# Kernel optimization log

Measured on AMD Instinct MI355X. Metric: run time of the kernel, lower is better.

Reference implementation:

```python
import math
import jax, jax.numpy as jnp
from jax import lax
import numpy as np

D_MODEL = 2048
BATCH = 4
SEQ = 2048
DEPTH = 2

MIX_W = 1024
CONV_W = 3
CONV_CH = MIX_W
S5_CH = MIX_W
S5_GROUP = 16
S5_GROUPS = S5_CH // S5_GROUP
S5_STATE = 64
SB_HEADS = 8
SB_BLOCK = 128
GLA_HEADS = 4
GLA_DK = MIX_W // 2 // GLA_HEADS
GLA_DV = MIX_W // GLA_HEADS
GLA_RANK = 16
GLA_TAU = 16.0
GLA_CHUNK = 16
D_FF = ((-(-8 * D_MODEL // 3)) + 255) // 256 * 256
DEEPNORM_ALPHA = (2.0 * DEPTH) ** 0.25
DEEPNORM_BETA = (8.0 * DEPTH) ** -0.25
IN_SPLITS = (CONV_CH, CONV_CH, CONV_CH,
             S5_CH,
             MIX_W, MIX_W, MIX_W,
             GLA_HEADS * GLA_DK, GLA_HEADS * GLA_DK,
             GLA_HEADS * GLA_DV, GLA_HEADS * GLA_DV,
             GLA_RANK,
             D_MODEL, D_MODEL, D_MODEL, D_MODEL)
IN_WIDTH = sum(IN_SPLITS)


def _layer_norm(x, eps=1e-5):
    x32 = x.astype(jnp.float32)
    mu = jnp.mean(x32, axis=-1, keepdims=True)
    var = jnp.mean(jnp.square(x32 - mu), axis=-1, keepdims=True)
    return ((x32 - mu) * lax.rsqrt(var + eps)).astype(x.dtype)


def _short_conv(b_gate, c_gate, x_in, conv_w):
    h = c_gate * x_in
    y = lax.conv_general_dilated(h, conv_w[:, None, :].astype(h.dtype), (1,), [(CONV_W - 1, 0)],
                                 dimension_numbers=('NWC', 'WIO', 'NWC'),
                                 feature_group_count=h.shape[-1])
    return b_gate * y


def _s5(u, lam_re, lam_im, b_re, b_im, c_re, c_im, d_skip, log_dt):
    f32 = jnp.float32
    bsz, seq, _ = u.shape
    u32 = u.astype(f32)
    ug = u32.reshape(bsz, seq, S5_GROUPS, S5_GROUP)
    lr, li = lam_re.astype(f32), lam_im.astype(f32)
    dt = jnp.exp(log_dt.astype(f32))[:, None]
    mag = jnp.exp(lr * dt)
    ang = li * dt
    ab_re, ab_im = mag * jnp.cos(ang), mag * jnp.sin(ang)
    den = lr * lr + li * li
    nr, ni = ab_re - 1.0, ab_im
    f_re = (nr * lr + ni * li) / den
    f_im = (ni * lr - nr * li) / den
    br, bi = b_re.astype(f32), b_im.astype(f32)
    bb_re = f_re[..., None] * br - f_im[..., None] * bi
    bb_im = f_re[..., None] * bi + f_im[..., None] * br
    xr = jnp.einsum('blgh,gph->blgp', ug, bb_re)
    xi = jnp.einsum('blgh,gph->blgp', ug, bb_im)
    a_re = jnp.broadcast_to(ab_re, xr.shape)
    a_im = jnp.broadcast_to(ab_im, xr.shape)

    def combine(e1, e2):
        a1r, a1i, b1r, b1i = e1
        a2r, a2i, b2r, b2i = e2
        return (a1r * a2r - a1i * a2i,
                a1r * a2i + a1i * a2r,
                a2r * b1r - a2i * b1i + b2r,
                a2r * b1i + a2i * b1r + b2i)

    _, _, sr, si = lax.associative_scan(combine, (a_re, a_im, xr, xi), axis=1)
    y = (jnp.einsum('blgp,ghp->blgh', sr, c_re.astype(f32))
         - jnp.einsum('blgp,ghp->blgh', si, c_im.astype(f32)))
    y = y.reshape(bsz, seq, S5_CH) + d_skip.astype(f32) * u32
    return y.astype(u.dtype)


def _stick_breaking(q, k, v):
    bsz, seq, nh, dh = q.shape
    q = q * dh ** -0.5
    outs = []
    for i in range(seq // SB_BLOCK):
        t0 = i * SB_BLOCK
        kv_len = t0 + SB_BLOCK
        q_blk = q[:, t0:kv_len]
        k_blk, v_blk = k[:, :kv_len], v[:, :kv_len]
        z = jnp.einsum('bthd,bshd->bhts', q_blk, k_blk).astype(jnp.float32)
        t_pos = t0 + jnp.arange(SB_BLOCK)[:, None]
        s_pos = jnp.arange(kv_len)[None, :]
        mask = s_pos < t_pos
        log_beta = jax.nn.log_sigmoid(z)
        log_1m = jnp.where(mask, jax.nn.log_sigmoid(-z), 0.0)
        tail = lax.cumsum(log_1m, axis=3, reverse=True) - log_1m
        w = jnp.where(mask, jnp.exp(log_beta + tail), 0.0)
        outs.append(jnp.einsum('bhts,bshd->bthd', w.astype(v.dtype), v_blk))
    return jnp.concatenate(outs, axis=1)


def _gla_chunked(q, k, v, log_a):
    f32 = jnp.float32
    bsz, seq, nh, dk = q.shape
    dv = v.shape[-1]
    n = seq // GLA_CHUNK

    def chunks(t):
        return t.astype(f32).reshape(bsz, n, GLA_CHUNK, nh, t.shape[-1]).transpose(0, 3, 1, 2, 4)

    qc = chunks(q) * dk ** -0.5
    kc, vc, la = chunks(k), chunks(v), chunks(log_a)
    b = jnp.cumsum(la, axis=3)
    causal = jnp.tril(jnp.ones((GLA_CHUNK, GLA_CHUNK), bool))
    diff = b[:, :, :, :, None, :] - b[:, :, :, None, :, :]
    decay = jnp.exp(jnp.where(causal[:, :, None], diff, -jnp.inf))
    scores = jnp.einsum('bhntk,bhnsk,bhntsk->bhnts', qc, kc, decay)
    o_intra = jnp.einsum('bhnts,bhnsv->bhntv', scores, vc)
    b_end = b[:, :, :, -1:, :]
    q_dec = qc * jnp.exp(b)
    k_dec = kc * jnp.exp(b_end - b)
    a_end = jnp.exp(b_end[:, :, :, 0, :])

    def step(state, inp):
        q_n, k_n, v_n, a_n = inp
        o_n = jnp.einsum('bhtk,bhkv->bhtv', q_n, state)
        state = a_n[..., None] * state + jnp.einsum('bhsk,bhsv->bhkv', k_n, v_n)
        return state, o_n

    xs = (jnp.moveaxis(q_dec, 2, 0), jnp.moveaxis(k_dec, 2, 0),
          jnp.moveaxis(vc, 2, 0), jnp.moveaxis(a_end, 2, 0))
    s0 = jnp.zeros((bsz, nh, dk, dv), f32)
    _, o_inter = lax.scan(step, s0, xs)
    o = o_intra + jnp.moveaxis(o_inter, 0, 2)
    return o.transpose(0, 2, 3, 1, 4).reshape(bsz, seq, nh, dv).astype(q.dtype)


def _hybrid_mixer(h, w_in, conv_w, w_conv_out, lam_re, lam_im, b_re, b_im, c_re, c_im, d_skip,
                  log_dt, w_s5_val, w_s5_gate, w_sb_out, gla_w_gate, gla_b_gate, gla_norm_g,
                  w_gla_out, w_o):
    bsz, seq, _ = h.shape
    proj = h @ w_in
    split_at = np.cumsum(IN_SPLITS)[:-1].tolist()
    (cv_b, cv_c, cv_x, s5_u, sb_q, sb_k, sb_v, gl_q, gl_k, gl_v, gl_r, gl_lr,
     g_conv, g_s5, g_sb, g_gla) = jnp.split(proj, split_at, axis=-1)

    def heads(t, nh):
        return t.reshape(bsz, seq, nh, -1)

    y_conv = _short_conv(cv_b, cv_c, cv_x, conv_w) @ w_conv_out
    s = jax.nn.gelu(_s5(s5_u, lam_re, lam_im, b_re, b_im, c_re, c_im, d_skip, log_dt))
    y_s5 = (s @ w_s5_val) * jax.nn.sigmoid(s @ w_s5_gate)
    o_sb = _stick_breaking(heads(sb_q, SB_HEADS), heads(sb_k, SB_HEADS), heads(sb_v, SB_HEADS))
    y_sb = o_sb.reshape(bsz, seq, MIX_W) @ w_sb_out
    log_a = jax.nn.log_sigmoid((gl_lr @ gla_w_gate + gla_b_gate).astype(jnp.float32)) / GLA_TAU
    o_gla = _gla_chunked(heads(gl_q, GLA_HEADS), heads(gl_k, GLA_HEADS), heads(gl_v, GLA_HEADS),
                         log_a.reshape(bsz, seq, GLA_HEADS, GLA_DK))
    o_gla = _layer_norm(o_gla) * gla_norm_g.reshape(GLA_HEADS, GLA_DV)
    y_gla = (o_gla.reshape(bsz, seq, MIX_W) * jax.nn.silu(gl_r)) @ w_gla_out
    merged = (jax.nn.sigmoid(g_conv) * y_conv + jax.nn.sigmoid(g_s5) * y_s5
              + jax.nn.sigmoid(g_sb) * y_sb + jax.nn.sigmoid(g_gla) * y_gla)
    return merged @ w_o


def setup_inputs(seed: int = 0) -> dict:
    key = jax.random.key(seed)
    ks = jax.random.split(key, 32)
    f32 = jnp.float32

    def nrm(i, shape, scale):
        return jax.random.normal(ks[i], shape, f32) * scale

    L, D = DEPTH, D_MODEL
    G, P, H = S5_GROUPS, S5_STATE, S5_GROUP
    return {
        'x': nrm(0, (BATCH, SEQ, D), 1.0),
        'c': nrm(1, (BATCH, D), 1.0),
        'ada_w': nrm(2, (L, D, 6 * D), 0.5 * D ** -0.5),
        'ada_b': nrm(3, (L, 6 * D), 0.02),
        'w_in': nrm(4, (L, D, IN_WIDTH), D ** -0.5),
        'conv_w': nrm(5, (L, CONV_W, CONV_CH), CONV_W ** -0.5),
        'w_conv_out': nrm(6, (L, CONV_CH, D), CONV_CH ** -0.5),
        's5_lam_re': -0.5 + nrm(7, (L, G, P), 0.01),
        's5_lam_im': jnp.pi * jnp.arange(P, dtype=f32) + nrm(8, (L, G, P), 0.01),
        's5_b_re': nrm(9, (L, G, P, H), (2 * H) ** -0.5),
        's5_b_im': nrm(10, (L, G, P, H), (2 * H) ** -0.5),
        's5_c_re': nrm(11, (L, G, H, P), P ** -0.5),
        's5_c_im': nrm(12, (L, G, H, P), P ** -0.5),
        's5_d': nrm(13, (L, S5_CH), 1.0),
        's5_log_dt': jax.random.uniform(ks[14], (L, G), f32, math.log(1e-3), math.log(1e-1)),
        'w_s5_val': nrm(15, (L, S5_CH, D), S5_CH ** -0.5),
        'w_s5_gate': nrm(16, (L, S5_CH, D), S5_CH ** -0.5),
        'w_sb_out': nrm(17, (L, MIX_W, D), MIX_W ** -0.5),
        'gla_w_gate': nrm(18, (L, GLA_RANK, GLA_HEADS * GLA_DK), GLA_RANK ** -0.5),
        'gla_b_gate': nrm(19, (L, GLA_HEADS * GLA_DK), 0.1),
        'gla_norm_g': 1.0 + nrm(20, (L, GLA_HEADS * GLA_DV), 0.02),
        'w_gla_out': nrm(21, (L, MIX_W, D), MIX_W ** -0.5),
        'w_o': nrm(22, (L, D, D), DEEPNORM_BETA * D ** -0.5),
        'ln1_g': 1.0 + nrm(23, (L, D), 0.02),
        'ln1_b': nrm(24, (L, D), 0.02),
        'ffn_w_gate': nrm(25, (L, D, D_FF), D ** -0.5),
        'ffn_w_up': nrm(26, (L, D, D_FF), D ** -0.5),
        'ffn_w_down': nrm(27, (L, D_FF, D), DEEPNORM_BETA * D_FF ** -0.5),
        'ln2_g': 1.0 + nrm(28, (L, D), 0.02),
        'ln2_b': nrm(29, (L, D), 0.02),
    }


def reference(x, c, ada_w, ada_b, w_in, conv_w, w_conv_out, s5_lam_re, s5_lam_im, s5_b_re, s5_b_im,
              s5_c_re, s5_c_im, s5_d, s5_log_dt, w_s5_val, w_s5_gate, w_sb_out, gla_w_gate,
              gla_b_gate, gla_norm_g, w_gla_out, w_o, ln1_g, ln1_b, ffn_w_gate, ffn_w_up,
              ffn_w_down, ln2_g, ln2_b):
    for l in range(DEPTH):
        mod = jax.nn.silu(c) @ ada_w[l] + ada_b[l]
        sh1, sc1, gt1, sh2, sc2, gt2 = [m[:, None, :] for m in jnp.split(mod, 6, axis=-1)]
        h = _layer_norm(x) * (1.0 + sc1) + sh1
        mix = _hybrid_mixer(h, w_in[l], conv_w[l], w_conv_out[l], s5_lam_re[l], s5_lam_im[l],
                            s5_b_re[l], s5_b_im[l], s5_c_re[l], s5_c_im[l], s5_d[l], s5_log_dt[l],
                            w_s5_val[l], w_s5_gate[l], w_sb_out[l], gla_w_gate[l], gla_b_gate[l],
                            gla_norm_g[l], w_gla_out[l], w_o[l])
        x = _layer_norm(DEEPNORM_ALPHA * x + gt1 * mix) * ln1_g[l] + ln1_b[l]
        h = _layer_norm(x) * (1.0 + sc2) + sh2
        ff = (jax.nn.silu(h @ ffn_w_gate[l]) * (h @ ffn_w_up[l])) @ ffn_w_down[l]
        x = _layer_norm(DEEPNORM_ALPHA * x + gt2 * ff) * ln2_g[l] + ln2_b[l]
    return x
```

## Files before the change

### kernel.hip

```cpp
#include <hip/hip_runtime.h>
#include <hip/hip_cooperative_groups.h>
#include <cstdio>
#include <cstdint>
namespace cg = cooperative_groups;

#define LAS __attribute__((address_space(3)))
typedef unsigned short bf16_t;
typedef short bf16x8 __attribute__((ext_vector_type(8)));
typedef short s16x4 __attribute__((ext_vector_type(4)));
typedef float f32x4 __attribute__((ext_vector_type(4)));
typedef unsigned u32x4 __attribute__((ext_vector_type(4)));
typedef unsigned u32x2 __attribute__((ext_vector_type(2)));

constexpr int DM = 2048, NB = 4, SEQ = 2048, MTOK = NB * SEQ, NPROJ = 18688, NIN = 18448, DFF = 5632, NGU = 2 * DFF;
constexpr int C_CVB = 0, C_CVC = 1024, C_CVX = 2048, C_S5U = 3072, C_SBQ = 4096, C_SBK = 5120, C_SBV = 6144, C_GLQ = 7168,
              C_GLK = 7680, C_GLV = 8192, C_GLR = 9216, C_GCONV = 10240, C_GS5 = 12288, C_GSB = 14336, C_GGLA = 16384, C_GLLR = 18432;
constexpr int BR_CONV = 0, BR_S5 = 1024, BR_SB = 2048, BR_GLA = 3072, NBR = 4096;
constexpr float ALPHA = 1.41421356237f;
constexpr float QSCALE = 0.08838834764831845f;

constexpr size_t MiB = 1u << 20;
constexpr size_t W_LAYER = 167 * MiB;
constexpr size_t WO_WIN = 0, WO_WBR = 73 * MiB, WO_WO = 93 * MiB, WO_WGU = 101 * MiB, WO_WD = 145 * MiB;
constexpr size_t WS_W = 0;
constexpr size_t WS_S5M = 334 * MiB;
constexpr size_t S5_LAYER = 17 * MiB, S5O_MROW = 0, S5O_MIN = 12 * MiB, S5O_A16 = 16 * MiB;
constexpr size_t WS_MOD = 368 * MiB;
constexpr size_t WS_H = 369 * MiB;
constexpr size_t WS_PROJ = 401 * MiB;
constexpr size_t WS_ACT = WS_PROJ;
constexpr size_t WS_BR = 693 * MiB;
constexpr size_t WS_Y = 757 * MiB;
constexpr size_t WS_MB = 821 * MiB;
constexpr size_t WS_X1 = 853 * MiB;
constexpr size_t WS_SLOC = 917 * MiB;
constexpr size_t WS_SPREV = 933 * MiB;
constexpr size_t WS_BCUM = 941 * MiB;
constexpr size_t WS_AEND = 957 * MiB;
constexpr size_t WS_LCT = 958 * MiB;
constexpr size_t WS_SNT = 1022 * MiB;
constexpr size_t WS_CTL = 1054 * MiB;
constexpr size_t CTL_BYTES = 16384;
constexpr size_t WS_END = 1055 * MiB;

constexpr int LDS_BYTES = 147456;

__device__ __forceinline__ float bf2f(unsigned u) { return __builtin_bit_cast(float, u << 16); }
__device__ __forceinline__ unsigned f2bf(float f) { unsigned u = __builtin_bit_cast(unsigned, f); return (u + 0x7fffu + ((u >> 16) & 1u)) >> 16; }
__device__ __forceinline__ unsigned pk2(float lo, float hi) { return f2bf(lo) | (f2bf(hi) << 16); }
__device__ __forceinline__ float lo16(unsigned w) { return __builtin_bit_cast(float, w << 16); }
__device__ __forceinline__ float hi16(unsigned w) { return __builtin_bit_cast(float, w & 0xffff0000u); }
__device__ __forceinline__ float sigm(float x) { return 1.f / (1.f + __expf(-x)); }
__device__ __forceinline__ float siluf_(float x) { return x / (1.f + __expf(-x)); }
// ... 4 lines not shown
    for (int o = 1; o < 64; o <<= 1) v += __shfl_xor(v, o);
    return v;
}
#define MFMA16(a, b, c) __builtin_amdgcn_mfma_f32_16x16x32_bf16((a), (b), (c), 0, 0, 0)

namespace pg8 {
constexpr int BM = 256, BK = 64, HALF = 128, HTB = HALF * BK * 2, NXCD = 8, WGM = 8;
__host__ __device__ __forceinline__ int lds_byte(int r, int c) { const int st = (r >> 4) * 2 + (c >> 5), rr = r & 15, cc = c & 31, ob = rr * 64 + cc * 2; return st * 1024 + (ob ^ (((ob >> 9) & 1) << 5)); }
__host__ __device__ __forceinline__ void stage_rc(int b, int& R, int& C) { const int st = b / 1024, sb = b % 1024, swz = sb ^ (((sb >> 9) & 1) << 5); R = (st >> 1) * 16 + swz / 64; C = (st & 1) * 32 + (swz % 64) / 2; }
__host__ __device__ __forceinline__ int perm32(int rho) { const int n = rho >> 4, i = rho & 15; return 8 * (i >> 2) + 4 * n + (i & 3); }

struct Unit { int pm, pn, acol, mode; };
struct Gemm { const bf16_t* A; const bf16_t* Bt; int lda, ldb, K; };

struct StaticOrder {
    int nM, nN, nwg, G, c;
    __device__ void init(int M, int N, int G_, int c_) { nM = M / BM; nN = N / BM; nwg = nM * nN; G = G_; c = c_; }
    __device__ bool next(int i, Unit& u) const {
        const long L = (long)i * G + c; if (L >= nwg) return false;
        int wgid = (int)L; { const int q = nwg / NXCD, r = nwg % NXCD, xcd = wgid % NXCD, off = wgid / NXCD; wgid = (xcd < r ? xcd * (q + 1) : r * (q + 1) + (xcd - r) * q) + off; }
        const int nig = WGM * nN, gid = wgid / nig, fm = gid * WGM, gsz = (nM - fm) < WGM ? (nM - fm) : WGM;
        u.pm = fm + ((wgid % nig) % gsz); u.pn = (wgid % nig) / gsz; u.acol = 0; u.mode = 0; return true;
    }
};
struct BranchOrder {
    int G, c;
    __device__ bool next(int i, Unit& u) const {
        const int L = (i / 5) * G + c; if (L >= 256) return false;
        const int sub = i % 5, pn8 = L & 7; u.pm = L >> 3;
        if (sub == 0) { u.pn = pn8; u.acol = BR_CONV; u.mode = 0; }
        else if (sub == 1) { u.pn = 8 + pn8; u.acol = BR_SB; u.mode = 1; }
        else if (sub == 2) { u.pn = 16 + pn8; u.acol = BR_GLA; u.mode = 2; }
        else { u.pn = 24 + 2 * pn8 + (sub - 3); u.acol = BR_S5; u.mode = 3; }
        return true;
    }
};

template <class Epi, class Sched>
__device__ __forceinline__ void gemm_phase(LAS unsigned char* lds, const Gemm g, const Sched& S, const Epi& E, int tid) {
    const int wid = __builtin_amdgcn_readfirstlane(tid >> 6), lane = tid & 63, wr = wid >> 2, wc = wid & 3, fr = lane & 15, fq = lane >> 4;
    const int K = g.K, nt = K / BK;
    unsigned voffA[2], voffB[2];
#pragma unroll
// ... 106 lines not shown
#pragma unroll
                    for (int i = 0; i < 4; ++i) r[n * 4 + i] = siluf_(acc[ai][0][m][n][i]) * acc[ai][1][m][n][i];
                u32x4 w; w.x = pk2(r[0], r[1]); w.y = pk2(r[2], r[3]); w.z = pk2(r[4], r[5]); w.w = pk2(r[6], r[7]);
                *(u32x4*)rowp = w; }
    }
};
struct EpiResid {
    const float* X; const float* gate; float* Y;
    __device__ __forceinline__ void operator()(const f32x4 (&acc)[2][2][4][2], const Unit& u, int wr, int wc, int fr, int fq) const {
        const int row0 = u.pm * BM + wr * 64 + fr, col0 = u.pn * BM + wc * 32 + 8 * fq;
        const float* gp = gate + (size_t)(u.pm >> 3) * 12288 + col0;
#pragma unroll
        for (int bj = 0; bj < 2; ++bj) {
            const f32x4 g0 = *(const f32x4*)(gp + bj * HALF), g1 = *(const f32x4*)(gp + bj * HALF + 4);
#pragma unroll
            for (int ai = 0; ai < 2; ++ai)
#pragma unroll
                for (int m = 0; m < 4; ++m) { const size_t off = (size_t)(row0 + ai * HALF + m * 16) * DM + col0 + bj * HALF;
                    const f32x4 x0 = *(const f32x4*)(X + off), x1 = *(const f32x4*)(X + off + 4);
                    *(f32x4*)(Y + off) = x0 * ALPHA + g0 * acc[ai][bj][m][0];
                    *(f32x4*)(Y + off + 4) = x1 * ALPHA + g1 * acc[ai][bj][m][1]; }
        }
    }
};
struct EpiBranch {
    const bf16_t* P; float* MG; bf16_t* MBF;
    __device__ __forceinline__ void operator()(const f32x4 (&acc)[2][2][4][2], const Unit& u, int wr, int wc, int fr, int fq) const {
        const int row0 = u.pm * BM + wr * 64 + fr;
        if (u.mode < 3) {
            const int col0 = u.pn * BM - u.mode * 2048 + wc * 32 + 8 * fq;
            const int gcol = (u.mode == 0 ? C_GCONV : (u.mode == 1 ? C_GSB : C_GGLA));
#pragma unroll
            for (int ai = 0; ai < 2; ++ai)
#pragma unroll
                for (int m = 0; m < 4; ++m) { const int row = row0 + ai * HALF + m * 16;
#pragma unroll
                    for (int bj = 0; bj < 2; ++bj) { const int c = col0 + bj * HALF;
                        const u32x4 gw = *(const u32x4*)(P + (size_t)row * NPROJ + gcol + c);
                        f32x4 r0, r1;
                        r0[0] = sigm(lo16(gw.x)) * acc[ai][bj][m][0][0]; r0[1] = sigm(hi16(gw.x)) * acc[ai][bj][m][0][1];
                        r0[2] = sigm(lo16(gw.y)) * acc[ai][bj][m][0][2]; r0[3] = sigm(hi16(gw.y)) * acc[ai][bj][m][0][3];
                        r1[0] = sigm(lo16(gw.z)) * acc[ai][bj][m][1][0]; r1[1] = sigm(hi16(gw.z)) * acc[ai][bj][m][1][1];
                        r1[2] = sigm(lo16(gw.w)) * acc[ai][bj][m][1][2]; r1[3] = sigm(hi16(gw.w)) * acc[ai][bj][m][1][3];
                        float* mp = MG + (size_t)row * DM + c;
                        if (u.mode != 0) { r0 += *(const f32x4*)mp; r1 += *(const f32x4*)(mp + 4); }
                        *(f32x4*)mp = r0; *(f32x4*)(mp + 4) = r1; } }
        } else {
            const int col0 = (u.pn - 24) * HALF + wc * 32 + 8 * fq;
#pragma unroll
            for (int ai = 0; ai < 2; ++ai)
#pragma unroll
                for (int m = 0; m < 4; ++m) { const int row = row0 + ai * HALF + m * 16;
                    const u32x4 gw = *(const u32x4*)(P + (size_t)row * NPROJ + C_GS5 + col0);
                    const float* mp = MG + (size_t)row * DM + col0;
                    const f32x4 m0 = *(const f32x4*)mp, m1 = *(const f32x4*)(mp + 4);
                    float r[8];
                    r[0] = m0[0] + sigm(lo16(gw.x)) * acc[ai][0][m][0][0] * sigm(acc[ai][1][m][0][0]);
                    r[1] = m0[1] + sigm(hi16(gw.x)) * acc[ai][0][m][0][1] * sigm(acc[ai][1][m][0][1]);
                    r[2] = m0[2] + sigm(lo16(gw.y)) * acc[ai][0][m][0][2] * sigm(acc[ai][1][m][0][2]);
                    r[3] = m0[3] + sigm(hi16(gw.y)) * acc[ai][0][m][0][3] * sigm(acc[ai][1][m][0][3]);
                    r[4] = m1[0] + sigm(lo16(gw.z)) * acc[ai][0][m][1][0] * sigm(acc[ai][1][m][1][0]);
                    r[5] = m1[1] + sigm(hi16(gw.z)) * acc[ai][0][m][1][1] * sigm(acc[ai][1][m][1][1]);
                    r[6] = m1[2] + sigm(lo16(gw.w)) * acc[ai][0][m][1][2] * sigm(acc[ai][1][m][1][2]);
                    r[7] = m1[3] + sigm(hi16(gw.w)) * acc[ai][0][m][1][3] * sigm(acc[ai][1][m][1][3]);
                    u32x4 w; w.x = pk2(r[0], r[1]); w.y = pk2(r[2], r[3]); w.z = pk2(r[4], r[5]); w.w = pk2(r[6], r[7]);
                    *(u32x4*)(MBF + (size_t)row * DM + col0) = w; }
        }
    }
};
}

struct Args { const float* in[30]; float* out; unsigned char* ws; int ph_lo, ph_hi; };
enum { I_X = 0, I_C, I_ADAW, I_ADAB, I_WIN, I_CONVW, I_WCO, I_LRE, I_LIM, I_BRE, I_BIM, I_CRE, I_CIM, I_S5D, I_LOGDT, I_WS5V, I_WS5G, I_WSB,
       I_GLAWG, I_GLABG, I_GLANG, I_WGLA, I_WO, I_LN1G, I_LN1B, I_FFG, I_FFU, I_FFD, I_LN2G, I_LN2B };

__device__ __forceinline__ void tr_item(const float* srcp, int ld, int k0, bf16_t* WT, int Kd, int n0, float* scr, int lane) {
    const int r4 = lane >> 4, n4 = (lane & 15) * 4;
    f32x4 v[16];
#pragma unroll
    for (int i = 0; i < 16; ++i) v[i] = srcp ? *(const f32x4*)(srcp + (size_t)(k0 + 4 * i + r4) * ld) : (f32x4){0.f, 0.f, 0.f, 0.f};
#pragma unroll
    for (int i = 0; i < 16; ++i) { float* d = scr + (4 * i + r4) * 65 + n4; d[0] = v[i][0]; d[1] = v[i][1]; d[2] = v[i][2]; d[3] = v[i][3]; }
    __builtin_amdgcn_s_waitcnt(0); asm volatile("" ::: "memory");
    const int c = lane & 7;
#pragma unroll
    for (int j = 0; j < 8; ++j) { const int n = (lane >> 3) + 8 * j; const float* s = scr + (8 * c) * 65 + n;
        u32x4 o; o.x = pk2(s[0 * 65], s[1 * 65]); o.y = pk2(s[2 * 65], s[3 * 65]); o.z = pk2(s[4 * 65], s[5 * 65]); o.w = pk2(s[6 * 65], s[7 * 65]);
        *(u32x4*)(WT + (size_t)(n0 + n) * Kd + k0 + 8 * c) = o; }
    __builtin_amdgcn_s_waitcnt(0); asm volatile("" ::: "memory");
}

__device__ __forceinline__ void p0_transposes(const Args& a, unsigned char* smem, int gw, int ngw, int wave, int lane) {
    float* scr = (float*)(smem + wave * 16640);
    constexpr int C0 = 32 * 292, C1 = 16 * 160, C2 = 32 * 32, C3 = 32 * 176, C4 = 88 * 32, CL = C0 + C1 + C2 + C3 + C4;
    for (int it = gw; it < 2 * CL; it += ngw) {
        const int l = it / CL; int r = it % CL;
        unsigned char* wl = a.ws + WS_W + (size_t)l * W_LAYER;
        const int nl = (lane & 15) * 4;
        if (r < C0) { const int kb = r / 292, nb = r % 292, j = nb * 64 + nl;
            const float* base = a.in[I_WIN] + (size_t)l * DM * NIN;
            const float* sp = j < 10240 ? base + j : (j < 18432 ? base + j + 16 : (j < 18448 ? base + (j - 8192) : nullptr));
            tr_item(sp, NIN, kb * 64, (bf16_t*)(wl + WO_WIN), DM, nb * 64, scr, lane); continue; }
        r -= C0;
        if (r < C1) { const int kb = r / 160, nb = r % 160, j = nb * 64 + nl; const float* sp;
            if (j < 2048) sp = a.in[I_WCO] + (size_t)l * 1024 * DM + j;
            else if (j < 4096) sp = a.in[I_WSB] + (size_t)l * 1024 * DM + (j - 2048);
            else if (j < 6144) sp = a.in[I_WGLA] + (size_t)l * 1024 * DM + (j - 4096);
            else { const int rr = j - 6144, tile = rr >> 8, w = rr & 255; sp = (w < 128 ? a.in[I_WS5V] : a.in[I_WS5G]) + (size_t)l * 1024 * DM + tile * 128 + (w & 127); }
            tr_item(sp, DM, kb * 64, (bf16_t*)(wl + WO_WBR), 1024, nb * 64, scr, lane); continue; }
        r -= C1;
        if (r < C2) { const int kb = r / 32, nb = r % 32, j = nb * 64 + nl;
            tr_item(a.in[I_WO] + (size_t)l * DM * DM + j, DM, kb * 64, (bf16_t*)(wl + WO_WO), DM, nb * 64, scr, lane); continue; }
        r -= C2;
        if (r < C3) { const int kb = r / 176, nb = r % 176, j = nb * 64 + nl; const int tile = j >> 8, w = j & 255;
// ... 113 lines not shown
#pragma unroll
    for (int j = 0; j < 3; ++j) { const int dtk = 2 - j; if (t - dtk < 0) continue;
        const bf16_t* pj = pr - (size_t)dtk * NPROJ;
        const u32x4 cc = *(const u32x4*)(pj + C_CVC + c8), xx = *(const u32x4*)(pj + C_CVX + c8);
        const f32x4 w0 = *(const f32x4*)(cw + j * 1024 + c8), w1 = *(const f32x4*)(cw + j * 1024 + c8 + 4);
        accv[0] += w0[0] * lo16(cc.x) * lo16(xx.x); accv[1] += w0[1] * hi16(cc.x) * hi16(xx.x);
        accv[2] += w0[2] * lo16(cc.y) * lo16(xx.y); accv[3] += w0[3] * hi16(cc.y) * hi16(xx.y);
        accv[4] += w1[0] * lo16(cc.z) * lo16(xx.z); accv[5] += w1[1] * hi16(cc.z) * hi16(xx.z);
        accv[6] += w1[2] * lo16(cc.w) * lo16(xx.w); accv[7] += w1[3] * hi16(cc.w) * hi16(xx.w); }
    const u32x4 bb = *(const u32x4*)(pr + C_CVB + c8);
    u32x4 o; o.x = pk2(accv[0] * lo16(bb.x), accv[1] * hi16(bb.x)); o.y = pk2(accv[2] * lo16(bb.y), accv[3] * hi16(bb.y));
    o.z = pk2(accv[4] * lo16(bb.z), accv[5] * hi16(bb.z)); o.w = pk2(accv[6] * lo16(bb.w), accv[7] * hi16(bb.w));
    *(u32x4*)(BR + (size_t)m * NBR + BR_CONV + c8) = o;
}

__device__ __forceinline__ void s5a_item(const bf16_t* P, const bf16_t* MIN, float* SLOC, int wi, int lane) {
    const int g = wi >> 5, ct = wi & 31, c16 = lane & 15, q = lane >> 4;
    const int cc = ct * 16 + c16, b = cc >> 7, c = cc & 127;
    bf16x8 bf[8];
#pragma unroll
    for (int ks = 0; ks < 8; ++ks) bf[ks] = *(const bf16x8*)(P + (size_t)(b * SEQ + c * 16 + 2 * ks + (q >> 1)) * NPROJ + C_S5U + g * 16 + (q & 1) * 8);
    const bf16_t* Mg = MIN + (size_t)g * 128 * 256;
    float* out = SLOC + ((size_t)(b * 128 + c) * 64 + g) * 128;
#pragma unroll
    for (int rt = 0; rt < 8; ++rt) { f32x4 acc = {0.f, 0.f, 0.f, 0.f};
#pragma unroll
        for (int ks = 0; ks < 8; ++ks) { const bf16x8 af = *(const bf16x8*)(Mg + (size_t)(16 * rt + c16) * 256 + 32 * ks + 8 * q); acc = MFMA16(af, bf[ks], acc); }
        *(f32x4*)(out + 16 * rt + 4 * q) = acc; }
}

// ... 20 lines not shown
        const float y0 = acc[0] + dv[0] * lo16(uw.x), y1 = acc[1] + dv[1] * hi16(uw.x), y2 = acc[2] + dv[2] * lo16(uw.y), y3 = acc[3] + dv[3] * hi16(uw.y);
        u32x2 o; o.x = pk2(gelu_tanh(y0), gelu_tanh(y1)); o.y = pk2(gelu_tanh(y2), gelu_tanh(y3));
        *(u32x2*)(BR + m * NBR + BR_S5 + g * 16 + 4 * q) = o; }
}

__device__ __forceinline__ void stage_vt64(const bf16_t* P, size_t m0, int vcol0, bf16_t* VT, int tid) {
#pragma unroll
    for (int i = 0; i < 4; ++i) { const int id = tid + 512 * i, t = id >> 5, v8 = (id & 31) * 8;
        const u32x4 vv = *(const u32x4*)(P + (m0 + t) * NPROJ + vcol0 + v8);
        VT[(v8 + 0) * 72 + t] = (bf16_t)(vv.x & 0xffffu); VT[(v8 + 1) * 72 + t] = (bf16_t)(vv.x >> 16);
        VT[(v8 + 2) * 72 + t] = (bf16_t)(vv.y & 0xffffu); VT[(v8 + 3) * 72 + t] = (bf16_t)(vv.y >> 16);
        VT[(v8 + 4) * 72 + t] = (bf16_t)(vv.z & 0xffffu); VT[(v8 + 5) * 72 + t] = (bf16_t)(vv.z >> 16);
        VT[(v8 + 6) * 72 + t] = (bf16_t)(vv.w & 0xffffu); VT[(v8 + 7) * 72 + t] = (bf16_t)(vv.w >> 16); }
}

__device__ __forceinline__ void glaa_item(const bf16_t* P, const float* wgate, const float* bgate, float* BCUM, float* AEND, float* LCT, unsigned char* smem, int it, int tid) {
    const int bh = it >> 5, cn = it & 31, b = bh >> 2, h = bh & 3; const size_t m0 = (size_t)b * SEQ + cn * 64;
    const int lane = tid & 63, w = tid >> 6, c16 = lane & 15, q = lane >> 4;
    float* lrs = (float*)smem;
    float* part = (float*)(smem + 4096);
    bf16_t* KdT = (bf16_t*)(smem + 8192);
    bf16_t* VT = (bf16_t*)(smem + 8192 + 18432);
    if (tid < 128) { const int t = tid >> 1, hf = tid & 1; const u32x4 v = *(const u32x4*)(P + (m0 + t) * NPROJ + C_GLLR + hf * 8);
        float* d = lrs + t * 16 + hf * 8; d[0] = lo16(v.x); d[1] = hi16(v.x); d[2] = lo16(v.y); d[3] = hi16(v.y); d[4] = lo16(v.z); d[5] = hi16(v.z); d[6] = lo16(v.w); d[7] = hi16(v.w); }
    stage_vt64(P, m0, C_GLV + h * 256, VT, tid);
    __syncthreads();
    const int k = tid & 127, tg = tid >> 7;
    float wg[16];
#pragma unroll
    for (int r = 0; r < 16; ++r) wg[r] = wgate[r * 512 + h * 128 + k];
    const float bias = bgate[h * 128 + k];
    float bl[16]; float run = 0.f;
#pragma unroll
    for (int tt = 0; tt < 16; ++tt) { const float* lr = lrs + (16 * tg + tt) * 16; float z = bias;
#pragma unroll
        for (int r = 0; r < 16; ++r) z += lr[r] * wg[r];
        const float la = (fminf(z, 0.f) - __logf(1.f + __expf(-fabsf(z)))) * (1.f / 16.f);
        run += la; bl[tt] = run; }
    part[tg * 128 + k] = run;
// ... 245 lines not shown
    __syncthreads();
}

constexpr int NPH = 23;
__global__ void __launch_bounds__(512, 2) mk_fwd(Args a) {
    extern __shared__ __attribute__((aligned(16))) unsigned char smem[];
    cg::grid_group grid = cg::this_grid();
    int tid = threadIdx.x, lane = tid & 63, wave = __builtin_amdgcn_readfirstlane(tid >> 6);
    int G = gridDim.x, bid = blockIdx.x, gw = bid * 8 + wave, ngw = G * 8;
    LAS unsigned char* lds = (LAS unsigned char*)smem;
    unsigned char* ws = a.ws;
    float* MOD = (float*)(ws + WS_MOD);
    bf16_t* H = (bf16_t*)(ws + WS_H); bf16_t* PROJ = (bf16_t*)(ws + WS_PROJ); bf16_t* ACT = (bf16_t*)(ws + WS_ACT);
    bf16_t* BR = (bf16_t*)(ws + WS_BR); float* Y = (float*)(ws + WS_Y); bf16_t* MBF = (bf16_t*)(ws + WS_MB); float* X1 = (float*)(ws + WS_X1);
    float* SLOC = (float*)(ws + WS_SLOC); bf16_t* SPREV = (bf16_t*)(ws + WS_SPREV); float* BCUM = (float*)(ws + WS_BCUM);
    float* AEND = (float*)(ws + WS_AEND); float* LCT = (float*)(ws + WS_LCT); bf16_t* SNT = (bf16_t*)(ws + WS_SNT);
    const int lo = a.ph_lo, hi = a.ph_hi;
    volatile LAS unsigned* xst = (volatile LAS unsigned*)(lds + LDS_BYTES - 64);
    if (tid == 0) { xst[0] = 0u; xst[1] = 0u; }
    __syncthreads();
    XcdBarrier xbar = xcd_barrier_post((unsigned*)(ws + WS_CTL), xst);
#define IN(k) (lo <= (k) && (k) < hi)
#ifndef REPMASK
#define REPMASK 0u
#endif
#define REPS(kind) ((((unsigned)(REPMASK) >> (kind)) & 1u) ? 2 : 1)
#define PHASE(k, kind) if (IN(k)) for (int rep_ = 0; rep_ < REPS(kind); ++rep_, (rep_ < REPS(kind) ? (xcd_barrier(xbar), 0) : 0))
#define SEAM(k) do { if (IN(k) && IN((k) + 1)) { if ((k) == 0) grid.sync(); else xcd_barrier(xbar); } FRESH(); } while (0)
#define FRESH() do { tid = threadIdx.x; asm volatile("" : "+v"(tid)); lane = tid & 63; wave = __builtin_amdgcn_readfirstlane(tid >> 6); bid = blockIdx.x; asm volatile("" : "+s"(bid)); G = gridDim.x; asm volatile("" : "+s"(G)); gw = bid * 8 + wave; ngw = G * 8; } while (0)

    PHASE(0, 0) {
        {
            float* sc = (float*)smem;
            for (int i = tid; i < NB * DM; i += 512) sc[i] = siluf_(a.in[I_C][i]);
            __syncthreads();
            for (int it = bid; it < 384; it += G) p0_adaln_item(a, smem, it, tid);
            __syncthreads();
// ... 1 lines not shown
        for (int it = bid; it < 128; it += G) p0_s5pre_item(a, smem, it, tid);
        __syncthreads();
        p0_transposes(a, smem, gw, ngw, wave, lane);
        __syncthreads();
    }
    SEAM(0);

    for (int l = 0; l < 2; ++l) {
        const int pb = 1 + 11 * l;
        const unsigned char* wl = ws + WS_W + (size_t)l * W_LAYER;
        const unsigned char* s5w = ws + WS_S5M + (size_t)l * S5_LAYER;
        const float* modl = MOD + (size_t)l * 4 * 12288;
        const float* xin = l == 0 ? a.in[I_X] : a.out;
        PHASE(pb + 0, 1) if (l == 0) ln_phase(xin, nullptr, nullptr, nullptr, modl + 2048, modl, H, gw, ngw, lane);
        if (l == 0) SEAM(pb + 0);
        PHASE(pb + 1, 2) { pg8::Gemm g{H, (const bf16_t*)(wl + WO_WIN), DM, DM, DM}; pg8::StaticOrder S; S.init(MTOK, NPROJ, G, bid);
            pg8::EpiBf16 E{PROJ, NPROJ}; pg8::gemm_phase(lds, g, S, E, tid); }
        SEAM(pb + 1);
        PHASE(pb + 2, 3) {
#ifndef REP_ATTN
#define REP_ATTN 1
#endif
#ifndef REP_GLAA
#define REP_GLAA 1
#endif
            for (int rr = 0; rr < REP_ATTN; ++rr) for (int u = bid; u < 256; u += G) attn_unit(PROJ, BR, smem, u, tid);
            for (int rr = 0; rr < REP_GLAA; ++rr) for (int it = bid; it < 512; it += G) glaa_item(PROJ, a.in[I_GLAWG] + (size_t)l * 16 * 512, a.in[I_GLABG] + l * 512, BCUM, AEND, LCT, smem, it, tid);
            for (int it = gw; it < 2048; it += ngw) s5a_item(PROJ, (const bf16_t*)(s5w + S5O_MIN), SLOC, it, lane);
            for (int it = bid; it < 2048; it += G) conv_item(PROJ, BR, a.in[I_CONVW] + (size_t)l * 3 * 1024, it, tid);
        }
        SEAM(pb + 2);
        PHASE(pb + 3, 4) {
            for (int it = bid; it < 32 + 1024; it += G) {
                if (it < 32) { const int idx = it * 512 + tid, b = idx >> 12, g = (idx >> 6) & 63, p = idx & 63;
                    const float2 ab = ((const float2*)(s5w + S5O_A16))[g * 64 + p]; float sr = 0.f, si = 0.f;
#pragma unroll 4
                    for (int c = 0; c < 128; ++c) { const size_t base = ((size_t)(b * 128 + c) * 64 + g) * 128;
                        SPREV[base + p] = (bf16_t)f2bf(sr); SPREV[base + 64 + p] = (bf16_t)f2bf(si);
                        const float lr = SLOC[base + p], li = SLOC[base + 64 + p];
                        const float nr = ab.x * sr - ab.y * si + lr, ni = ab.x * si + ab.y * sr + li; sr = nr; si = ni; } }
                else { const int idx = (it - 32) * 512 + tid, bh = idx >> 15, e = idx & 32767, k = e & 127; float s = 0.f;
#pragma unroll 4
                    for (int cn = 0; cn < 32; ++cn) { const size_t base = (size_t)(bh * 32 + cn);
                        SNT[base * 32768 + e] = (bf16_t)f2bf(s);
                        s = AEND[base * 128 + k] * s + LCT[base * 32768 + e]; } }
            }
        }
        SEAM(pb + 3);
        PHASE(pb + 4, 5) {
            for (int it = bid; it < 512; it += G) glac_item(PROJ, BCUM, SNT, a.in[I_GLANG] + l * 1024, BR, smem, it, tid);
            for (int it = gw; it < 2048; it += ngw) s5c_item(PROJ, (const bf16_t*)(s5w + S5O_MROW), SPREV, a.in[I_S5D] + l * 1024, BR, it, lane);
        }
        SEAM(pb + 4);
        PHASE(pb + 5, 6) { pg8::Gemm g{BR, (const bf16_t*)(wl + WO_WBR), NBR, 1024, 1024}; pg8::BranchOrder S{G, bid};
            pg8::EpiBranch E{PROJ, Y, MBF}; pg8::gemm_phase(lds, g, S, E, tid); }
        SEAM(pb + 5);
        PHASE(pb + 6, 7) { pg8::Gemm g{MBF, (const bf16_t*)(wl + WO_WO), DM, DM, DM}; pg8::StaticOrder S; S.init(MTOK, DM, G, bid);
            pg8::EpiResid E{xin, modl + 2 * 2048, Y}; pg8::gemm_phase(lds, g, S, E, tid); }
        SEAM(pb + 6);
        PHASE(pb + 7, 8) ln_phase(Y, a.in[I_LN1G] + l * DM, a.in[I_LN1B] + l * DM, X1, modl + 4 * 2048, modl + 3 * 2048, H, gw, ngw, lane);
        SEAM(pb + 7);
        PHASE(pb + 8, 9) { pg8::Gemm g{H, (const bf16_t*)(wl + WO_WGU), DM, DM, DM}; pg8::StaticOrder S; S.init(MTOK, NGU, G, bid);
            pg8::EpiGateUp E{ACT}; pg8::gemm_phase(lds, g, S, E, tid); }
        SEAM(pb + 8);
        PHASE(pb + 9, 10) { pg8::Gemm g{ACT, (const bf16_t*)(wl + WO_WD), DFF, DFF, DFF}; pg8::StaticOrder S; S.init(MTOK, DM, G, bid);
            pg8::EpiResid E{X1, modl + 5 * 2048, Y}; pg8::gemm_phase(lds, g, S, E, tid); }
        SEAM(pb + 9);
        PHASE(pb + 10, 11) { const float* modn = MOD + (size_t)(l + 1) * 4 * 12288;
            ln_phase(Y, a.in[I_LN2G] + l * DM, a.in[I_LN2B] + l * DM, a.out, l == 0 ? modn + 2048 : nullptr, l == 0 ? modn : nullptr, H, gw, ngw, lane); }
        if (l == 0) SEAM(pb + 10);
    }
#undef IN
#undef SEAM
}

#ifndef MK_SPLIT
#define MK_SPLIT 0
#endif
extern "C" void kernel_launch(void* const* d_in, const int* in_sizes, int n_in, void* d_out, int out_size, void* d_ws, size_t ws_size, hipStream_t stream) {
    static int grid = 0;
// ... 24 lines not shown
```

Before: 4.164 ms.

## Split GLA low-rank gate columns out of the input-projection GEMM into MFMA side task

The combined input projection previously padded its width to 18688 to cover the 16 rank columns, which added a whole extra 256-wide tile column. The width is now 18432 and the rank-16 projection is computed separately by a small MFMA routine, run by two waves per block after the GEMM, into a float buffer that the GLA item reads. The residual and branch epilogues are also restructured to issue all global loads before the arithmetic so that more memory latency overlaps. Debug knobs (DUP_*) are added that default to 0.

```diff
diff --git a/kernel.hip b/kernel.hip
--- a/kernel.hip
+++ b/kernel.hip
@@ -12,9 +12,9 @@
 typedef unsigned u32x4 __attribute__((ext_vector_type(4)));
 typedef unsigned u32x2 __attribute__((ext_vector_type(2)));
 
-constexpr int DM = 2048, NB = 4, SEQ = 2048, MTOK = NB * SEQ, NPROJ = 18688, NIN = 18448, DFF = 5632, NGU = 2 * DFF;
+constexpr int DM = 2048, NB = 4, SEQ = 2048, MTOK = NB * SEQ, NPROJ = 18432, NIN = 18448, DFF = 5632, NGU = 2 * DFF;
 constexpr int C_CVB = 0, C_CVC = 1024, C_CVX = 2048, C_S5U = 3072, C_SBQ = 4096, C_SBK = 5120, C_SBV = 6144, C_GLQ = 7168,
-              C_GLK = 7680, C_GLV = 8192, C_GLR = 9216, C_GCONV = 10240, C_GS5 = 12288, C_GSB = 14336, C_GGLA = 16384, C_GLLR = 18432;
+              C_GLK = 7680, C_GLV = 8192, C_GLR = 9216, C_GCONV = 10240, C_GS5 = 12288, C_GSB = 14336, C_GGLA = 16384;
 constexpr int BR_CONV = 0, BR_S5 = 1024, BR_SB = 2048, BR_GLA = 3072, NBR = 4096;
 constexpr float ALPHA = 1.41421356237f;
 constexpr float QSCALE = 0.08838834764831845f;
@@ -37,6 +37,7 @@
 constexpr size_t WS_SPREV = 933 * MiB;
 constexpr size_t WS_BCUM = 941 * MiB;
 constexpr size_t WS_AEND = 957 * MiB;
+constexpr size_t WS_LR = WS_AEND + 512 * 1024;
 constexpr size_t WS_LCT = 958 * MiB;
 constexpr size_t WS_SNT = 1022 * MiB;
 constexpr size_t WS_CTL = 1054 * MiB;
@@ -71,19 +72,19 @@
 struct Gemm { const bf16_t* A; const bf16_t* Bt; int lda, ldb, K; };
 
 struct StaticOrder {
-    int nM, nN, nwg, G, c;
+    int nM, nN, nwg, G, c, dup = 0;
     __device__ void init(int M, int N, int G_, int c_) { nM = M / BM; nN = N / BM; nwg = nM * nN; G = G_; c = c_; }
     __device__ bool next(int i, Unit& u) const {
-        const long L = (long)i * G + c; if (L >= nwg) return false;
+        const long L = (long)(i >> dup) * G + c; if (L >= nwg) return false;
         int wgid = (int)L; { const int q = nwg / NXCD, r = nwg % NXCD, xcd = wgid % NXCD, off = wgid / NXCD; wgid = (xcd < r ? xcd * (q + 1) : r * (q + 1) + (xcd - r) * q) + off; }
         const int nig = WGM * nN, gid = wgid / nig, fm = gid * WGM, gsz = (nM - fm) < WGM ? (nM - fm) : WGM;
         u.pm = fm + ((wgid % nig) % gsz); u.pn = (wgid % nig) / gsz; u.acol = 0; u.mode = 0; return true;
     }
 };
 struct BranchOrder {
-    int G, c;
+    int G, c, dup = 0;
     __device__ bool next(int i, Unit& u) const {
-        const int L = (i / 5) * G + c; if (L >= 256) return false;
+        const int L = ((i / 5) >> dup) * G + c; if (L >= 256) return false;
         const int sub = i % 5, pn8 = L & 7; u.pm = L >> 3;
         if (sub == 0) { u.pn = pn8; u.acol = BR_CONV; u.mode = 0; }
         else if (sub == 1) { u.pn = 8 + pn8; u.acol = BR_SB; u.mode = 1; }
@@ -220,12 +221,16 @@
         for (int bj = 0; bj < 2; ++bj) {
             const f32x4 g0 = *(const f32x4*)(gp + bj * HALF), g1 = *(const f32x4*)(gp + bj * HALF + 4);
 #pragma unroll
-            for (int ai = 0; ai < 2; ++ai)
+            for (int ai = 0; ai < 2; ++ai) {
+                f32x4 x0[4], x1[4];
 #pragma unroll
                 for (int m = 0; m < 4; ++m) { const size_t off = (size_t)(row0 + ai * HALF + m * 16) * DM + col0 + bj * HALF;
-                    const f32x4 x0 = *(const f32x4*)(X + off), x1 = *(const f32x4*)(X + off + 4);
-                    *(f32x4*)(Y + off) = x0 * ALPHA + g0 * acc[ai][bj][m][0];
-                    *(f32x4*)(Y + off + 4) = x1 * ALPHA + g1 * acc[ai][bj][m][1]; }
+                    x0[m] = *(const f32x4*)(X + off); x1[m] = *(const f32x4*)(X + off + 4); }
+#pragma unroll
+                for (int m = 0; m < 4; ++m) { const size_t off = (size_t)(row0 + ai * HALF + m * 16) * DM + col0 + bj * HALF;
+                    *(f32x4*)(Y + off) = x0[m] * ALPHA + g0 * acc[ai][bj][m][0];
+                    *(f32x4*)(Y + off + 4) = x1[m] * ALPHA + g1 * acc[ai][bj][m][1]; }
+            }
         }
     }
 };
@@ -236,41 +241,53 @@
         if (u.mode < 3) {
             const int col0 = u.pn * BM - u.mode * 2048 + wc * 32 + 8 * fq;
             const int gcol = (u.mode == 0 ? C_GCONV : (u.mode == 1 ? C_GSB : C_GGLA));
+            const bool rmw = u.mode != 0;
 #pragma unroll
             for (int ai = 0; ai < 2; ++ai)
 #pragma unroll
-                for (int m = 0; m < 4; ++m) { const int row = row0 + ai * HALF + m * 16;
-#pragma unroll
-                    for (int bj = 0; bj < 2; ++bj) { const int c = col0 + bj * HALF;
-                        const u32x4 gw = *(const u32x4*)(P + (size_t)row * NPROJ + gcol + c);
-                        f32x4 r0, r1;
-                        r0[0] = sigm(lo16(gw.x)) * acc[ai][bj][m][0][0]; r0[1] = sigm(hi16(gw.x)) * acc[ai][bj][m][0][1];
-                        r0[2] = sigm(lo16(gw.y)) * acc[ai][bj][m][0][2]; r0[3] = sigm(hi16(gw.y)) * acc[ai][bj][m][0][3];
-                        r1[0] = sigm(lo16(gw.z)) * acc[ai][bj][m][1][0]; r1[1] = sigm(hi16(gw.z)) * acc[ai][bj][m][1][1];
-                        r1[2] = sigm(lo16(gw.w)) * acc[ai][bj][m][1][2]; r1[3] = sigm(hi16(gw.w)) * acc[ai][bj][m][1][3];
-                        float* mp = MG + (size_t)row * DM + c;
-                        if (u.mode != 0) { r0 += *(const f32x4*)mp; r1 += *(const f32x4*)(mp + 4); }
-                        *(f32x4*)mp = r0; *(f32x4*)(mp + 4) = r1; } }
+                for (int mh = 0; mh < 2; ++mh) {
+                    u32x4 gw[2][2]; f32x4 m0[2][2], m1[2][2];
+#pragma unroll
+                    for (int mm = 0; mm < 2; ++mm)
+#pragma unroll
+                        for (int bj = 0; bj < 2; ++bj) { const int row = row0 + ai * HALF + (2 * mh + mm) * 16, c = col0 + bj * HALF;
+                            gw[mm][bj] = *(const u32x4*)(P + (size_t)row * NPROJ + gcol + c);
+                            if (rmw) { const float* mp = MG + (size_t)row * DM + c; m0[mm][bj] = *(const f32x4*)mp; m1[mm][bj] = *(const f32x4*)(mp + 4); }
+                            else { m0[mm][bj] = (f32x4){0.f, 0.f, 0.f, 0.f}; m1[mm][bj] = (f32x4){0.f, 0.f, 0.f, 0.f}; } }
+#pragma unroll
+                    for (int mm = 0; mm < 2; ++mm)
+#pragma unroll
+                        for (int bj = 0; bj < 2; ++bj) { const int m = 2 * mh + mm; const int row = row0 + ai * HALF + m * 16, c = col0 + bj * HALF;
+                            const u32x4 g = gw[mm][bj]; f32x4 r0 = m0[mm][bj], r1 = m1[mm][bj];
+                            r0[0] += sigm(lo16(g.x)) * acc[ai][bj][m][0][0]; r0[1] += sigm(hi16(g.x)) * acc[ai][bj][m][0][1];
+                            r0[2] += sigm(lo16(g.y)) * acc[ai][bj][m][0][2]; r0[3] += sigm(hi16(g.y)) * acc[ai][bj][m][0][3];
+                            r1[0] += sigm(lo16(g.z)) * acc[ai][bj][m][1][0]; r1[1] += sigm(hi16(g.z)) * acc[ai][bj][m][1][1];
+                            r1[2] += sigm(lo16(g.w)) * acc[ai][bj][m][1][2]; r1[3] += sigm(hi16(g.w)) * acc[ai][bj][m][1][3];
+                            float* mp = MG + (size_t)row * DM + c; *(f32x4*)mp = r0; *(f32x4*)(mp + 4) = r1; }
+                }
         } else {
             const int col0 = (u.pn - 24) * HALF + wc * 32 + 8 * fq;
 #pragma unroll
-            for (int ai = 0; ai < 2; ++ai)
+            for (int ai = 0; ai < 2; ++ai) {
+                u32x4 gw[4]; f32x4 m0[4], m1[4];
 #pragma unroll
                 for (int m = 0; m < 4; ++m) { const int row = row0 + ai * HALF + m * 16;
-                    const u32x4 gw = *(const u32x4*)(P + (size_t)row * NPROJ + C_GS5 + col0);
-                    const float* mp = MG + (size_t)row * DM + col0;
-                    const f32x4 m0 = *(const f32x4*)mp, m1 = *(const f32x4*)(mp + 4);
+                    gw[m] = *(const u32x4*)(P + (size_t)row * NPROJ + C_GS5 + col0);
+                    const float* mp = MG + (size_t)row * DM + col0; m0[m] = *(const f32x4*)mp; m1[m] = *(const f32x4*)(mp + 4); }
+#pragma unroll
+                for (int m = 0; m < 4; ++m) { const int row = row0 + ai * HALF + m * 16; const u32x4 g = gw[m];
                     float r[8];
-                    r[0] = m0[0] + sigm(lo16(gw.x)) * acc[ai][0][m][0][0] * sigm(acc[ai][1][m][0][0]);
-                    r[1] = m0[1] + sigm(hi16(gw.x)) * acc[ai][0][m][0][1] * sigm(acc[ai][1][m][0][1]);
-                    r[2] = m0[2] + sigm(lo16(gw.y)) * acc[ai][0][m][0][2] * sigm(acc[ai][1][m][0][2]);
-                    r[3] = m0[3] + sigm(hi16(gw.y)) * acc[ai][0][m][0][3] * sigm(acc[ai][1][m][0][3]);
-                    r[4] = m1[0] + sigm(lo16(gw.z)) * acc[ai][0][m][1][0] * sigm(acc[ai][1][m][1][0]);
-                    r[5] = m1[1] + sigm(hi16(gw.z)) * acc[ai][0][m][1][1] * sigm(acc[ai][1][m][1][1]);
-                    r[6] = m1[2] + sigm(lo16(gw.w)) * acc[ai][0][m][1][2] * sigm(acc[ai][1][m][1][2]);
-                    r[7] = m1[3] + sigm(hi16(gw.w)) * acc[ai][0][m][1][3] * sigm(acc[ai][1][m][1][3]);
+                    r[0] = m0[m][0] + sigm(lo16(g.x)) * acc[ai][0][m][0][0] * sigm(acc[ai][1][m][0][0]);
+                    r[1] = m0[m][1] + sigm(hi16(g.x)) * acc[ai][0][m][0][1] * sigm(acc[ai][1][m][0][1]);
+                    r[2] = m0[m][2] + sigm(lo16(g.y)) * acc[ai][0][m][0][2] * sigm(acc[ai][1][m][0][2]);
+                    r[3] = m0[m][3] + sigm(hi16(g.y)) * acc[ai][0][m][0][3] * sigm(acc[ai][1][m][0][3]);
+                    r[4] = m1[m][0] + sigm(lo16(g.z)) * acc[ai][0][m][1][0] * sigm(acc[ai][1][m][1][0]);
+                    r[5] = m1[m][1] + sigm(hi16(g.z)) * acc[ai][0][m][1][1] * sigm(acc[ai][1][m][1][1]);
+                    r[6] = m1[m][2] + sigm(lo16(g.w)) * acc[ai][0][m][1][2] * sigm(acc[ai][1][m][1][2]);
+                    r[7] = m1[m][3] + sigm(hi16(g.w)) * acc[ai][0][m][1][3] * sigm(acc[ai][1][m][1][3]);
                     u32x4 w; w.x = pk2(r[0], r[1]); w.y = pk2(r[2], r[3]); w.z = pk2(r[4], r[5]); w.w = pk2(r[6], r[7]);
                     *(u32x4*)(MBF + (size_t)row * DM + col0) = w; }
+            }
         }
     }
 };
@@ -298,12 +315,12 @@
 
 __device__ __forceinline__ void p0_transposes(const Args& a, unsigned char* smem, int gw, int ngw, int wave, int lane) {
     float* scr = (float*)(smem + wave * 16640);
-    constexpr int C0 = 32 * 292, C1 = 16 * 160, C2 = 32 * 32, C3 = 32 * 176, C4 = 88 * 32, CL = C0 + C1 + C2 + C3 + C4;
+    constexpr int C0 = 32 * 289, C1 = 16 * 160, C2 = 32 * 32, C3 = 32 * 176, C4 = 88 * 32, CL = C0 + C1 + C2 + C3 + C4;
     for (int it = gw; it < 2 * CL; it += ngw) {
         const int l = it / CL; int r = it % CL;
         unsigned char* wl = a.ws + WS_W + (size_t)l * W_LAYER;
         const int nl = (lane & 15) * 4;
-        if (r < C0) { const int kb = r / 292, nb = r % 292, j = nb * 64 + nl;
+        if (r < C0) { const int kb = r / 289, nb = r % 289, j = nb * 64 + nl;
             const float* base = a.in[I_WIN] + (size_t)l * DM * NIN;
             const float* sp = j < 10240 ? base + j : (j < 18432 ? base + j + 16 : (j < 18448 ? base + (j - 8192) : nullptr));
             tr_item(sp, NIN, kb * 64, (bf16_t*)(wl + WO_WIN), DM, nb * 64, scr, lane); continue; }
@@ -447,6 +464,20 @@
     *(u32x4*)(BR + (size_t)m * NBR + BR_CONV + c8) = o;
 }
 
+__device__ __forceinline__ void lr_item(const bf16_t* Hh, const bf16_t* Wlr, float* LR, int it, int lane) {
+    const int c16 = lane & 15, q = lane >> 4;
+    const bf16_t* ap = Hh + (size_t)(16 * it + c16) * DM + 8 * q; const bf16_t* bp = Wlr + (size_t)c16 * DM + 8 * q;
+    f32x4 acc = {0.f, 0.f, 0.f, 0.f};
+#pragma unroll 1
+    for (int k0 = 0; k0 < 64; k0 += 8) { bf16x8 af[8], bfr[8];
+#pragma unroll
+        for (int u = 0; u < 8; ++u) { af[u] = *(const bf16x8*)(ap + 32 * (k0 + u)); bfr[u] = *(const bf16x8*)(bp + 32 * (k0 + u)); }
+#pragma unroll
+        for (int u = 0; u < 8; ++u) acc = MFMA16(af[u], bfr[u], acc); }
+#pragma unroll
+    for (int j = 0; j < 4; ++j) LR[(size_t)(16 * it + 4 * q + j) * 16 + c16] = acc[j];
+}
+
 __device__ __forceinline__ void s5a_item(const bf16_t* P, const bf16_t* MIN, float* SLOC, int wi, int lane) {
     const int g = wi >> 5, ct = wi & 31, c16 = lane & 15, q = lane >> 4;
     const int cc = ct * 16 + c16, b = cc >> 7, c = cc & 127;
@@ -497,15 +528,14 @@
         VT[(v8 + 6) * 72 + t] = (bf16_t)(vv.w & 0xffffu); VT[(v8 + 7) * 72 + t] = (bf16_t)(vv.w >> 16); }
 }
 
-__device__ __forceinline__ void glaa_item(const bf16_t* P, const float* wgate, const float* bgate, float* BCUM, float* AEND, float* LCT, unsigned char* smem, int it, int tid) {
+__device__ __forceinline__ void glaa_item(const bf16_t* P, const float* LR, const float* wgate, const float* bgate, float* BCUM, float* AEND, float* LCT, unsigned char* smem, int it, int tid) {
     const int bh = it >> 5, cn = it & 31, b = bh >> 2, h = bh & 3; const size_t m0 = (size_t)b * SEQ + cn * 64;
     const int lane = tid & 63, w = tid >> 6, c16 = lane & 15, q = lane >> 4;
     float* lrs = (float*)smem;
     float* part = (float*)(smem + 4096);
     bf16_t* KdT = (bf16_t*)(smem + 8192);
     bf16_t* VT = (bf16_t*)(smem + 8192 + 18432);
-    if (tid < 128) { const int t = tid >> 1, hf = tid & 1; const u32x4 v = *(const u32x4*)(P + (m0 + t) * NPROJ + C_GLLR + hf * 8);
-        float* d = lrs + t * 16 + hf * 8; d[0] = lo16(v.x); d[1] = hi16(v.x); d[2] = lo16(v.y); d[3] = hi16(v.y); d[4] = lo16(v.z); d[5] = hi16(v.z); d[6] = lo16(v.w); d[7] = hi16(v.w); }
+    if (tid < 256) *(f32x4*)(lrs + 4 * tid) = *(const f32x4*)(LR + m0 * 16 + 4 * tid);
     stage_vt64(P, m0, C_GLV + h * 256, VT, tid);
     __syncthreads();
     const int k = tid & 127, tg = tid >> 7;
@@ -781,13 +811,28 @@
     bf16_t* H = (bf16_t*)(ws + WS_H); bf16_t* PROJ = (bf16_t*)(ws + WS_PROJ); bf16_t* ACT = (bf16_t*)(ws + WS_ACT);
     bf16_t* BR = (bf16_t*)(ws + WS_BR); float* Y = (float*)(ws + WS_Y); bf16_t* MBF = (bf16_t*)(ws + WS_MB); float* X1 = (float*)(ws + WS_X1);
     float* SLOC = (float*)(ws + WS_SLOC); bf16_t* SPREV = (bf16_t*)(ws + WS_SPREV); float* BCUM = (float*)(ws + WS_BCUM);
-    float* AEND = (float*)(ws + WS_AEND); float* LCT = (float*)(ws + WS_LCT); bf16_t* SNT = (bf16_t*)(ws + WS_SNT);
+    float* AEND = (float*)(ws + WS_AEND); float* LRB = (float*)(ws + WS_LR); float* LCT = (float*)(ws + WS_LCT); bf16_t* SNT = (bf16_t*)(ws + WS_SNT);
     const int lo = a.ph_lo, hi = a.ph_hi;
     volatile LAS unsigned* xst = (volatile LAS unsigned*)(lds + LDS_BYTES - 64);
     if (tid == 0) { xst[0] = 0u; xst[1] = 0u; }
     __syncthreads();
     XcdBarrier xbar = xcd_barrier_post((unsigned*)(ws + WS_CTL), xst);
 #define IN(k) (lo <= (k) && (k) < hi)
+#ifndef DUP_BR
+#define DUP_BR 0
+#endif
+#ifndef DUP_PROJ
+#define DUP_PROJ 0
+#endif
+#ifndef DUP_GU
+#define DUP_GU 0
+#endif
+#ifndef DUP_WO
+#define DUP_WO 0
+#endif
+#ifndef DUP_DOWN
+#define DUP_DOWN 0
+#endif
 #ifndef REPMASK
 #define REPMASK 0u
 #endif
@@ -819,8 +864,9 @@
         const float* xin = l == 0 ? a.in[I_X] : a.out;
         PHASE(pb + 0, 1) if (l == 0) ln_phase(xin, nullptr, nullptr, nullptr, modl + 2048, modl, H, gw, ngw, lane);
         if (l == 0) SEAM(pb + 0);
-        PHASE(pb + 1, 2) { pg8::Gemm g{H, (const bf16_t*)(wl + WO_WIN), DM, DM, DM}; pg8::StaticOrder S; S.init(MTOK, NPROJ, G, bid);
-            pg8::EpiBf16 E{PROJ, NPROJ}; pg8::gemm_phase(lds, g, S, E, tid); }
+        PHASE(pb + 1, 2) { pg8::Gemm g{H, (const bf16_t*)(wl + WO_WIN), DM, DM, DM}; pg8::StaticOrder S; S.init(MTOK, NPROJ, G, bid); S.dup = DUP_PROJ;
+            pg8::EpiBf16 E{PROJ, NPROJ}; pg8::gemm_phase(lds, g, S, E, tid);
+            if (wave < 2 && bid + G * wave < 512) lr_item(H, (const bf16_t*)(wl + WO_WIN) + (size_t)18432 * DM, LRB, bid + G * wave, lane); }
         SEAM(pb + 1);
         PHASE(pb + 2, 3) {
 #ifndef REP_ATTN
@@ -830,7 +876,7 @@
 #define REP_GLAA 1
 #endif
             for (int rr = 0; rr < REP_ATTN; ++rr) for (int u = bid; u < 256; u += G) attn_unit(PROJ, BR, smem, u, tid);
-            for (int rr = 0; rr < REP_GLAA; ++rr) for (int it = bid; it < 512; it += G) glaa_item(PROJ, a.in[I_GLAWG] + (size_t)l * 16 * 512, a.in[I_GLABG] + l * 512, BCUM, AEND, LCT, smem, it, tid);
+            for (int rr = 0; rr < REP_GLAA; ++rr) for (int it = bid; it < 512; it += G) glaa_item(PROJ, LRB, a.in[I_GLAWG] + (size_t)l * 16 * 512, a.in[I_GLABG] + l * 512, BCUM, AEND, LCT, smem, it, tid);
             for (int it = gw; it < 2048; it += ngw) s5a_item(PROJ, (const bf16_t*)(s5w + S5O_MIN), SLOC, it, lane);
             for (int it = bid; it < 2048; it += G) conv_item(PROJ, BR, a.in[I_CONVW] + (size_t)l * 3 * 1024, it, tid);
         }
@@ -857,18 +903,18 @@
             for (int it = gw; it < 2048; it += ngw) s5c_item(PROJ, (const bf16_t*)(s5w + S5O_MROW), SPREV, a.in[I_S5D] + l * 1024, BR, it, lane);
         }
         SEAM(pb + 4);
-        PHASE(pb + 5, 6) { pg8::Gemm g{BR, (const bf16_t*)(wl + WO_WBR), NBR, 1024, 1024}; pg8::BranchOrder S{G, bid};
+        PHASE(pb + 5, 6) { pg8::Gemm g{BR, (const bf16_t*)(wl + WO_WBR), NBR, 1024, 1024}; pg8::BranchOrder S{G, bid, DUP_BR};
             pg8::EpiBranch E{PROJ, Y, MBF}; pg8::gemm_phase(lds, g, S, E, tid); }
         SEAM(pb + 5);
-        PHASE(pb + 6, 7) { pg8::Gemm g{MBF, (const bf16_t*)(wl + WO_WO), DM, DM, DM}; pg8::StaticOrder S; S.init(MTOK, DM, G, bid);
+        PHASE(pb + 6, 7) { pg8::Gemm g{MBF, (const bf16_t*)(wl + WO_WO), DM, DM, DM}; pg8::StaticOrder S; S.init(MTOK, DM, G, bid); S.dup = DUP_WO;
             pg8::EpiResid E{xin, modl + 2 * 2048, Y}; pg8::gemm_phase(lds, g, S, E, tid); }
         SEAM(pb + 6);
         PHASE(pb + 7, 8) ln_phase(Y, a.in[I_LN1G] + l * DM, a.in[I_LN1B] + l * DM, X1, modl + 4 * 2048, modl + 3 * 2048, H, gw, ngw, lane);
         SEAM(pb + 7);
-        PHASE(pb + 8, 9) { pg8::Gemm g{H, (const bf16_t*)(wl + WO_WGU), DM, DM, DM}; pg8::StaticOrder S; S.init(MTOK, NGU, G, bid);
+        PHASE(pb + 8, 9) { pg8::Gemm g{H, (const bf16_t*)(wl + WO_WGU), DM, DM, DM}; pg8::StaticOrder S; S.init(MTOK, NGU, G, bid); S.dup = DUP_GU;
             pg8::EpiGateUp E{ACT}; pg8::gemm_phase(lds, g, S, E, tid); }
         SEAM(pb + 8);
-        PHASE(pb + 9, 10) { pg8::Gemm g{ACT, (const bf16_t*)(wl + WO_WD), DFF, DFF, DFF}; pg8::StaticOrder S; S.init(MTOK, DM, G, bid);
+        PHASE(pb + 9, 10) { pg8::Gemm g{ACT, (const bf16_t*)(wl + WO_WD), DFF, DFF, DFF}; pg8::StaticOrder S; S.init(MTOK, DM, G, bid); S.dup = DUP_DOWN;
             pg8::EpiResid E{X1, modl + 5 * 2048, Y}; pg8::gemm_phase(lds, g, S, E, tid); }
         SEAM(pb + 9);
         PHASE(pb + 10, 11) { const float* modn = MOD + (size_t)(l + 1) * 4 * 12288;
```

After: 4.018 ms. -3.5%, faster.
